# Kernel optimization log

Hardware: AMD Instinct MI355X
Metric: run time of the kernel (lower is better)

The kernel has to match this reference:

```python
"""One inference step (1 layer) of a hybrid decoder with parallel head groups (Hymba-style).

The layer reads one RMS-normalised input and applies a single combined input projection. Its columns are
partitioned between two mixers:
  A: RetNet multi-scale retention (8 heads, chunkwise-recurrent form, per-head RMS norm, swish gate)
  B: sliding-window (128) grouped-query softmax attention (8 q heads, 2 kv heads) with learned per-head
     sinks, QK-norm and ALiBi, computed in banded 128-query blocks.
The two mixer outputs are concatenated and passed through one output projection, followed by a residual
connection. Then pre-RMSNorm, a squared-ReLU MLP (4*D_MODEL) and another residual.

Inputs:
  x_prompt     (BATCH, SEQ, D_MODEL)              prompt tokens at positions 0..SEQ-1
  x_sample     (DEC_BATCH, DEC_SEQ, D_MODEL)      decode tokens at positions PAST_LEN..PAST_LEN+DEC_SEQ-1
  state_ret    (DEC_BATCH, N_RET_HEADS, HEAD_DIM, HEAD_DIM)  retention state after PAST_LEN tokens
  cache_swa_k  (DEC_BATCH, min(WINDOW,PAST_LEN), N_SWA_KV, HEAD_DIM)  last window keys (post QK-norm)
  cache_swa_v  (DEC_BATCH, min(WINDOW,PAST_LEN), N_SWA_KV, HEAD_DIM)  last window values
  weights: norm_mix_gain (D), w_in (D, IN_WIDTH), q_norm_gain (HEAD_DIM), k_norm_gain (HEAD_DIM),
           attn_sinks (N_SWA_HEADS), w_out (MIX_WIDTH, D), norm_ffn_gain (D), w_up (D, D_FF), w_down (D_FF, D)

Returns the tuple:
  (y_prompt (BATCH,SEQ,D), y_sample (DEC_BATCH,DEC_SEQ,D),
   state_ret_prompt (BATCH,H_R,HD,HD), cache_swa_k_prompt (BATCH,WINDOW,KV,HD), cache_swa_v_prompt (BATCH,WINDOW,KV,HD),
   state_ret_sample (DEC_BATCH,H_R,HD,HD), cache_swa_k_sample (DEC_BATCH,Wb,KV,HD), cache_swa_v_sample (DEC_BATCH,Wb,KV,HD))
"""
import jax, jax.numpy as jnp
from jax import lax
import numpy as np

D_MODEL = 1024
BATCH = 8
SEQ = 2048
DEPTH = 1
DEC_BATCH = 128
DEC_SEQ = 8
PAST_LEN = 16384

HEAD_DIM = 64
N_RET_HEADS = 8
RET_WIDTH = N_RET_HEADS * HEAD_DIM
N_SWA_HEADS = 8
N_SWA_KV = 2
SWA_GROUP = N_SWA_HEADS // N_SWA_KV
SWA_WIDTH = N_SWA_HEADS * HEAD_DIM
SWA_KV_WIDTH = N_SWA_KV * HEAD_DIM
MIX_WIDTH = RET_WIDTH + SWA_WIDTH
IN_WIDTH = 4 * RET_WIDTH + SWA_WIDTH + 2 * SWA_KV_WIDTH
D_FF = 4 * D_MODEL
WINDOW = 128
RET_CHUNK = 128
EPS = 1e-6
NEG_INF = -1e30


def rms_norm(x, gain=None):
    xf = x.astype(jnp.float32)
    y = xf * lax.rsqrt(jnp.mean(xf * xf, axis=-1, keepdims=True) + EPS)
    if gain is not None:
        y = y * gain.astype(jnp.float32)
    return y.astype(x.dtype)


def retention_log_decay():
    return jnp.log(1.0 - 2.0 ** (-5.0 - jnp.arange(N_RET_HEADS, dtype=jnp.float32)))


def alibi_slopes():
    return 2.0 ** (-8.0 * jnp.arange(1, N_SWA_HEADS + 1, dtype=jnp.float32) / N_SWA_HEADS)


def retention(q, k, v, s0, chunk):
    """Chunkwise-recurrent retention. q,k,v: (B,T,H,D); s0: (B,H,D,D). Exact per-token causal."""
    b, t, h, d = q.shape
    n = t // chunk
    dt = q.dtype
    log_g = retention_log_decay()
    idx = jnp.arange(chunk, dtype=jnp.float32)
    diff = idx[:, None] - idx[None, :]
    intra = jnp.where(diff >= 0, jnp.exp(log_g[:, None, None] * jnp.maximum(diff, 0.0)), 0.0).astype(dt)
    q_decay = jnp.exp(log_g[:, None] * (idx + 1.0)).astype(dt)
    k_decay = jnp.exp(log_g[:, None] * (chunk - 1.0 - idx)).astype(dt)
    s_decay = jnp.exp(log_g * chunk).astype(dt)
    k = k * (d ** -0.5)

    def to_chunks(a):
        return a.reshape(b, n, chunk, h, a.shape[-1]).transpose(1, 0, 3, 2, 4)

    qc, kc, vc = to_chunks(q), to_chunks(k), to_chunks(v)

    def step(s, inp):
        qi, ki, vi = inp
        scores = jnp.einsum('bhld,bhmd->bhlm', qi, ki) * intra
        o = (jnp.einsum('bhlm,bhme->bhle', scores, vi)
             + jnp.einsum('bhld,bhde->bhle', qi * q_decay[..., None], s))
        s = s * s_decay[:, None, None] + jnp.einsum('bhld,bhle->bhde', ki * k_decay[..., None], vi)
        return s, o

    s, o = lax.scan(step, s0.astype(dt), (qc, kc, vc))
    o = o.transpose(1, 0, 3, 2, 4).reshape(b, t, h, v.shape[-1])
    return o, s


def sink_softmax(scores, sinks):
    """scores (..., KV, G, Q, S) float32; sinks (H,). Softmax with an extra per-head sink logit, sink column dropped."""
    sink = sinks.astype(jnp.float32).reshape(N_SWA_KV, SWA_GROUP)[:, :, None, None]
    sink_col = jnp.broadcast_to(sink, scores.shape[:-1] + (1,))
    p = jax.nn.softmax(jnp.concatenate([scores, sink_col], axis=-1), axis=-1)
    return p[..., :-1]


def swa_prompt(q, k, v, sinks):
    """Banded sliding-window GQA. q (B,T,H,D); k,v (B,T,KV,D). Each 128-query block reads its own and the previous block."""
    b, t, h, d = q.shape
    w = WINDOW
    n = t // w
    qb = q.reshape(b, n, w, N_SWA_KV, SWA_GROUP, d)
    kb = k.reshape(b, n, w, N_SWA_KV, d)
    vb = v.reshape(b, n, w, N_SWA_KV, d)
    pad = jnp.zeros_like(kb[:, :1])
    kk = jnp.concatenate([jnp.concatenate([pad, kb[:, :-1]], axis=1), kb], axis=2)
    vv = jnp.concatenate([jnp.concatenate([pad.astype(vb.dtype), vb[:, :-1]], axis=1), vb], axis=2)
    i = jnp.arange(w)[:, None]
    j = jnp.arange(2 * w)[None, :]
    dist = w + i - j
    key_pos = jnp.arange(n)[:, None, None] * w - w + j[None]
    valid = (dist >= 0)[None] & (dist < w)[None] & (key_pos >= 0)
    slopes = alibi_slopes().reshape(N_SWA_KV, SWA_GROUP)[:, :, None, None]
    scores = jnp.einsum('bnqkgd,bnskd->bnkgqs', qb, kk).astype(jnp.float32) * (d ** -0.5)
    scores = scores - slopes * dist.astype(jnp.float32)
    scores = jnp.where(valid[None, :, None, None], scores, NEG_INF)
    probs = sink_softmax(scores, sinks).astype(v.dtype)
    out = jnp.einsum('bnkgqs,bnskd->bnqkgd', probs, vv)
    return out.reshape(b, t, h * d)


def swa_sample(q, k, v, kbuf, vbuf, sinks):
    """Decode sliding-window GQA over the window buffer plus the new tokens."""
    b, t, h, d = q.shape
    wb = kbuf.shape[1]
    kk = jnp.concatenate([kbuf.astype(k.dtype), k], axis=1)
    vv = jnp.concatenate([vbuf.astype(v.dtype), v], axis=1)
    i = jnp.arange(t)[:, None]
    j = jnp.arange(wb + t)[None, :]
    dist = wb + i - j
    valid = (dist >= 0) & (dist < WINDOW)
    slopes = alibi_slopes().reshape(N_SWA_KV, SWA_GROUP)[:, :, None, None]
    qg = q.reshape(b, t, N_SWA_KV, SWA_GROUP, d)
    scores = jnp.einsum('bqkgd,bskd->bkgqs', qg, kk).astype(jnp.float32) * (d ** -0.5)
    scores = scores - slopes * dist.astype(jnp.float32)
    scores = jnp.where(valid, scores, NEG_INF)
    probs = sink_softmax(scores, sinks).astype(v.dtype)
    out = jnp.einsum('bkgqs,bskd->bqkgd', probs, vv).reshape(b, t, h * d)
    return out, kk[:, -wb:], vv[:, -wb:]


def decoder_layer(x, ret_state, win_k, win_v, norm_mix_gain, w_in, q_norm_gain, k_norm_gain,
                  attn_sinks, w_out, norm_ffn_gain, w_up, w_down):
    b, t, _ = x.shape
    hn = rms_norm(x, norm_mix_gain)
    proj = hn @ w_in
    cuts = np.cumsum([RET_WIDTH] * 4 + [SWA_WIDTH, SWA_KV_WIDTH]).tolist()
    q_r, k_r, v_r, g_r, q_s, k_s, v_s = jnp.split(proj, cuts, axis=-1)

    q_r = q_r.reshape(b, t, N_RET_HEADS, HEAD_DIM)
    k_r = k_r.reshape(b, t, N_RET_HEADS, HEAD_DIM)
    v_r = v_r.reshape(b, t, N_RET_HEADS, HEAD_DIM)
    if ret_state is None:
        ret_state = jnp.zeros((b, N_RET_HEADS, HEAD_DIM, HEAD_DIM), x.dtype)
    chunk = RET_CHUNK if t % RET_CHUNK == 0 else t
    o_r, new_ret = retention(q_r, k_r, v_r, ret_state, chunk)
    o_r = rms_norm(o_r).reshape(b, t, RET_WIDTH) * jax.nn.silu(g_r)

    q_s = rms_norm(q_s.reshape(b, t, N_SWA_HEADS, HEAD_DIM), q_norm_gain)
    k_s = rms_norm(k_s.reshape(b, t, N_SWA_KV, HEAD_DIM), k_norm_gain)
    v_s = v_s.reshape(b, t, N_SWA_KV, HEAD_DIM)
    if win_k is None:
        o_s = swa_prompt(q_s, k_s, v_s, attn_sinks)
        new_k, new_v = k_s[:, -WINDOW:], v_s[:, -WINDOW:]
    else:
        o_s, new_k, new_v = swa_sample(q_s, k_s, v_s, win_k, win_v, attn_sinks)

    h = x + jnp.concatenate([o_r, o_s], axis=-1) @ w_out
    hf = rms_norm(h, norm_ffn_gain)
    h = h + jnp.square(jax.nn.relu(hf @ w_up)) @ w_down
    return h, new_ret, new_k, new_v


def setup_inputs(seed: int = 0) -> dict:
    key = jax.random.key(seed)
    ks = jax.random.split(key, 14)
    wb = min(WINDOW, PAST_LEN)
    f32 = jnp.float32
    return {
        "x_prompt": jax.random.normal(ks[0], (BATCH, SEQ, D_MODEL), f32),
        "x_sample": jax.random.normal(ks[1], (DEC_BATCH, DEC_SEQ, D_MODEL), f32),
        "state_ret": 0.5 * jax.random.normal(ks[2], (DEC_BATCH, N_RET_HEADS, HEAD_DIM, HEAD_DIM), f32),
        "cache_swa_k": jax.random.normal(ks[3], (DEC_BATCH, wb, N_SWA_KV, HEAD_DIM), f32),
        "cache_swa_v": jax.random.normal(ks[4], (DEC_BATCH, wb, N_SWA_KV, HEAD_DIM), f32),
        "norm_mix_gain": 1.0 + 0.02 * jax.random.normal(ks[5], (D_MODEL,), f32),
        "w_in": jax.random.normal(ks[6], (D_MODEL, IN_WIDTH), f32) * D_MODEL ** -0.5,
        "q_norm_gain": 1.0 + 0.02 * jax.random.normal(ks[7], (HEAD_DIM,), f32),
        "k_norm_gain": 1.0 + 0.02 * jax.random.normal(ks[8], (HEAD_DIM,), f32),
        "attn_sinks": jax.random.normal(ks[9], (N_SWA_HEADS,), f32),
        "w_out": jax.random.normal(ks[10], (MIX_WIDTH, D_MODEL), f32) * MIX_WIDTH ** -0.5,
        "norm_ffn_gain": 1.0 + 0.02 * jax.random.normal(ks[11], (D_MODEL,), f32),
        "w_up": jax.random.normal(ks[12], (D_MODEL, D_FF), f32) * D_MODEL ** -0.5,
        "w_down": jax.random.normal(ks[13], (D_FF, D_MODEL), f32) * D_FF ** -0.5,
    }


def reference(x_prompt, x_sample, state_ret, cache_swa_k, cache_swa_v, norm_mix_gain, w_in,
              q_norm_gain, k_norm_gain, attn_sinks, w_out, norm_ffn_gain, w_up, w_down):
    y_prompt, y_sample = x_prompt, x_sample
    for _ in range(DEPTH):
        y_prompt, ret_p, k_p, v_p = decoder_layer(
            y_prompt, None, None, None, norm_mix_gain, w_in, q_norm_gain, k_norm_gain,
            attn_sinks, w_out, norm_ffn_gain, w_up, w_down)
        y_sample, ret_s, k_s, v_s = decoder_layer(
            y_sample, state_ret, cache_swa_k, cache_swa_v, norm_mix_gain, w_in, q_norm_gain,
            k_norm_gain, attn_sinks, w_out, norm_ffn_gain, w_up, w_down)
    return (y_prompt, y_sample, ret_p, k_p, v_p, ret_s, k_s, v_s)
```

## Files before the change

### kernel.hip

```cpp
#include <hip/hip_runtime.h>
#include <hip/hip_cooperative_groups.h>
#include <cstdio>
#include <cstdint>
namespace cg = cooperative_groups;
namespace pg8 {
#define PG8_LAS __attribute__((address_space(3)))
typedef unsigned short bf16_t;
typedef short bf16x8 __attribute__((ext_vector_type(8)));
typedef float f32x4 __attribute__((ext_vector_type(4)));
typedef unsigned u32x4 __attribute__((ext_vector_type(4)));
constexpr int BM = 256, BK = 64, HALF = 128, HTB = HALF * BK * 2  , STAGE_BYTES = 8 * HTB, NXCD = 8, WGM = 8;

__host__ __device__ __forceinline__ int lds_byte(int r, int c) { const int st = (r >> 4) * 2 + (c >> 5), rr = r & 15, cc = c & 31, ob = rr * 64 + cc * 2; return st * 1024 + (ob ^ (((ob >> 9) & 1) << 5)); }
__host__ __device__ __forceinline__ void stage_rc(int b, int& R, int& C) { const int st = b / 1024, sb = b % 1024, swz = sb ^ (((sb >> 9) & 1) << 5); R = (st >> 1) * 16 + swz / 64; C = (st & 1) * 32 + (swz % 64) / 2; }
__host__ __device__ __forceinline__ int perm32(int rho) { const int n = rho >> 4, i = rho & 15; return 8 * (i >> 2) + 4 * n + (i & 3); }

struct Unit { int pm, pn; };
struct Gemm { const bf16_t* A; const bf16_t* Bt; int M, N, K; };

struct StaticOrder {
    int nM, nN, nwg, G, c;
    __host__ __device__ void init(int M, int N, int G_, int c_) { nM = M / BM; nN = N / BM; nwg = nM * nN; G = G_; c = c_; }
    __host__ __device__ bool next(int i, Unit& u) const {
        const long L = (long)i * G + c; if (L >= nwg) return false;
        int wgid = (int)L; { const int q = nwg / NXCD, r = nwg % NXCD, xcd = wgid % NXCD, off = wgid / NXCD; wgid = (xcd < r ? xcd * (q + 1) : r * (q + 1) + (xcd - r) * q) + off; }
        const int nig = WGM * nN, gid = wgid / nig, fm = gid * WGM, gsz = (nM - fm) < WGM ? (nM - fm) : WGM;
        u.pm = fm + ((wgid % nig) % gsz); u.pn = (wgid % nig) / gsz; return true;
    }
    __device__ __forceinline__ void a_ready(const Unit&) const {}
    __device__ __forceinline__ void done(const Unit&) const {}
};

__device__ __forceinline__ unsigned cvt_pk_bf16(float lo, float hi) { unsigned r; asm volatile("v_cvt_pk_bf16_f32 %0, %1, %2" : "=v"(r) : "v"(lo), "v"(hi)); return r; }
typedef float f32x2 __attribute__((ext_vector_type(2)));
typedef unsigned u32x2 __attribute__((ext_vector_type(2)));
constexpr int MROWS_PROMPT = 16384;
constexpr float RMS_EPS = 1e-6f;

template <int MODE> struct EpiBf16 {
    static constexpr bool PERM = true, AFTER_DRAIN = false;
    bf16_t* O; int ldc; const float* rowss;
    __device__ __forceinline__ void operator()(const f32x4 (&acc)[2][2][4][2], const Unit& u, int wr, int wc, int fr, int fq) const {
        const int row0 = u.pm * BM + wr * 64 + fr, col0 = u.pn * BM + wc * 32 + 8 * fq;
#pragma unroll
        for (int ai = 0; ai < 2; ++ai)
#pragma unroll
            for (int m = 0; m < 4; ++m) {
                const int row = row0 + ai * HALF + m * 16;
                float sc = 1.f;
                if (MODE == 1) sc = __builtin_amdgcn_rsqf(rowss[row] * (1.0f / 1024.0f) + RMS_EPS);
                bf16_t* rowp = O + (size_t)row * ldc + col0;
#pragma unroll
                for (int bj = 0; bj < 2; ++bj) {
                    f32x4 v0 = acc[ai][bj][m][0], v1 = acc[ai][bj][m][1];
                    if (MODE == 1) {
                        v0 = v0 * sc; v1 = v1 * sc;
#pragma unroll
                        for (int e = 0; e < 4; ++e) { const float a = fmaxf(v0[e], 0.f), b = fmaxf(v1[e], 0.f); v0[e] = a * a; v1[e] = b * b; }
                    }
                    u32x4 w; w.x = cvt_pk_bf16(v0[0], v0[1]); w.y = cvt_pk_bf16(v0[2], v0[3]); w.z = cvt_pk_bf16(v1[0], v1[1]); w.w = cvt_pk_bf16(v1[2], v1[3]);
                    *(u32x4*)(rowp + bj * HALF) = w;
                }
            }
    }
};

struct EpiRes {
    static constexpr bool PERM = false, AFTER_DRAIN = false;
    const float* xp; const float* xs; float* out; bf16_t* hb; float* rowss;
    __device__ __forceinline__ void operator()(const f32x4 (&acc)[2][2][4][2], const Unit& u, int wr, int wc, int fr, int fq) const {
        const int row0 = u.pm * BM + wr * 64 + fr, col0 = u.pn * BM + wc * 32 + 4 * fq;
#pragma unroll
        for (int ai = 0; ai < 2; ++ai)
#pragma unroll
            for (int m = 0; m < 4; ++m) {
                const int row = row0 + ai * HALF + m * 16;
                const float* xrow = (row < MROWS_PROMPT) ? xp + (size_t)row * 1024 : xs + (size_t)(row - MROWS_PROMPT) * 1024;
                float ss = 0.f;
#pragma unroll
                for (int bj = 0; bj < 2; ++bj)
#pragma unroll
                    for (int n = 0; n < 2; ++n) {
                        const int col = col0 + bj * HALF + n * 16;
                        const f32x4 h = *(const f32x4*)(xrow + col) + acc[ai][bj][m][n];
                        *(f32x4*)(out + (size_t)row * 1024 + col) = h;
                        ss += (h[0] * h[0] + h[1] * h[1]) + (h[2] * h[2] + h[3] * h[3]);
                        u32x2 w; w.x = cvt_pk_bf16(h[0], h[1]); w.y = cvt_pk_bf16(h[2], h[3]);
                        *(u32x2*)(hb + (size_t)row * 1024 + col) = w;
                    }
                ss += __shfl_xor(ss, 16); ss += __shfl_xor(ss, 32);
                if (fq == 0) __hip_atomic_fetch_add(rowss + row, ss, __ATOMIC_RELAXED, __HIP_MEMORY_SCOPE_AGENT);
            }
    }
};

struct EpiDown {
    static constexpr bool PERM = false, AFTER_DRAIN = false;
    float* out;
    __device__ __forceinline__ void operator()(const f32x4 (&acc)[2][2][4][2], const Unit& u, int wr, int wc, int fr, int fq) const {
        const int row0 = u.pm * BM + wr * 64 + fr, col0 = u.pn * BM + wc * 32 + 4 * fq;
#pragma unroll
        for (int ai = 0; ai < 2; ++ai)
#pragma unroll
            for (int m = 0; m < 4; ++m) {
                float* orow = out + (size_t)(row0 + ai * HALF + m * 16) * 1024 + col0;
#pragma unroll
                for (int bj = 0; bj < 2; ++bj)
#pragma unroll
                    for (int n = 0; n < 2; ++n) { float* p = orow + bj * HALF + n * 16; *(f32x4*)p = *(const f32x4*)p + acc[ai][bj][m][n]; }
            }
    }
};
template <class Epi, class Sched, bool ALIGN_EPI = false, bool SP2 = false>
__device__ __forceinline__ void gemm_phase(PG8_LAS unsigned char* lds, const Gemm g, const Sched& S, const Epi& E) {
    const int tid = threadIdx.x, wid = __builtin_amdgcn_readfirstlane(tid >> 6), lane = tid & 63, wr = wid >> 2, wc = wid & 3, fr = lane & 15, fq = lane >> 4;
    const int K = g.K, nt = K / BK;
    unsigned voffA[2], voffB[2];
#pragma unroll
    for (int i = 0; i < 2; ++i) { int R, C; stage_rc(tid * 16 + i * 8192, R, C); const int Rb = Epi::PERM ? ((R & ~31) + perm32(R & 31)) : R;
        voffA[i] = (unsigned)(R * K + C) * 2u; voffB[i] = (unsigned)(Rb * K + C) * 2u; }
    const size_t kstep = (size_t)(BK * 2);
    const size_t hstep = (size_t)HALF * K * 2;
    const size_t tstep = 2 * hstep;
    const unsigned ldsw = (unsigned)wid * 1024u;
    const int aoff = lds_byte(wr * 64 + fr, fq * 8), boff = lds_byte(wc * 32 + fr, fq * 8);
#define PG8_SA(b, h) (((b) * 2 + (h)) * HTB)
#define PG8_SB(b, h) ((4 + (b) * 2 + (h)) * HTB)
#define PG8_STAGE(bufoff, gbase, voff) do { _Pragma("unroll") for (int _i = 0; _i < 2; ++_i) \
        __builtin_amdgcn_global_load_lds((const unsigned*)((const char*)(gbase) + (voff)[_i]), (PG8_LAS unsigned*)(lds + (bufoff) + ldsw + _i * 8192), 16, 0, 0); } while (0)
#define PG8_LDA(dst, b, h) do { _Pragma("unroll") for (int m = 0; m < 4; ++m) _Pragma("unroll") for (int k = 0; k < 2; ++k) dst[m][k] = *(const PG8_LAS bf16x8*)(lds + PG8_SA(b, h) + aoff + m * 2048 + k * 1024); } while (0)
#define PG8_LDB(dst, b, h) do { _Pragma("unroll") for (int n = 0; n < 2; ++n) _Pragma("unroll") for (int k = 0; k < 2; ++k) dst[n][k] = *(const PG8_LAS bf16x8*)(lds + PG8_SB(b, h) + boff + n * 2048 + k * 1024); } while (0)
#define PG8_MMA(ai, bj, At, Bt) do { __builtin_amdgcn_s_setprio(1); _Pragma("unroll") for (int m = 0; m < 4; ++m) _Pragma("unroll") for (int n = 0; n < 2; ++n) _Pragma("unroll") for (int k = 0; k < 2; ++k) \
        acc[ai][bj][m][n] = __builtin_amdgcn_mfma_f32_16x16x32_bf16(Bt[n][k], At[m][k], acc[ai][bj][m][n], 0, 0, 0); __builtin_amdgcn_s_setprio(0); } while (0)
#define PG8_WAIT_V(n) asm volatile("s_waitcnt vmcnt(" #n ")" ::: "memory")
#define PG8_WAIT_L(n) asm volatile("s_waitcnt lgkmcnt(" #n ")" ::: "memory")
#define PG8_BAR __builtin_amdgcn_s_barrier()
#define PG8_SCHED __builtin_amdgcn_sched_barrier(0)
    Unit cur, nxt; int ui = 0;
    if (!S.next(0, cur)) return;
    f32x4 acc[2][2][4][2];
#pragma unroll
    for (int a = 0; a < 2; ++a)
#pragma unroll
        for (int b = 0; b < 2; ++b)
#pragma unroll
            for (int m = 0; m < 4; ++m)
#pragma unroll
                for (int n = 0; n < 2; ++n) acc[a][b][m][n] = (f32x4){0.f, 0.f, 0.f, 0.f};
    bf16x8 At[4][2], B0[2][2], B1[2][2];
    const char* cA = (const char*)g.A + (size_t)cur.pm * tstep; const char* cB = (const char*)g.Bt + (size_t)cur.pn * tstep;
    S.a_ready(cur);
    if constexpr (SP2) {
        PG8_STAGE(PG8_SB(0, 0), cB, voffB); PG8_STAGE(PG8_SB(0, 1), cB + hstep, voffB); PG8_STAGE(PG8_SA(0, 0), cA, voffA); PG8_STAGE(PG8_SA(0, 1), cA + hstep, voffA);
        if (wr == 1) PG8_BAR;
        PG8_WAIT_V(2); PG8_BAR;
        PG8_STAGE(PG8_SB(1, 0), cB + kstep, voffB); PG8_STAGE(PG8_SA(1, 0), cA + kstep, voffA); PG8_STAGE(PG8_SB(1, 1), cB + hstep + kstep, voffB);
        PG8_WAIT_V(6); PG8_BAR;
    } else {
        PG8_STAGE(PG8_SB(0, 0), cB, voffB); PG8_STAGE(PG8_SA(0, 0), cA, voffA); PG8_STAGE(PG8_SB(0, 1), cB + hstep, voffB); PG8_STAGE(PG8_SA(0, 1), cA + hstep, voffA);
        if (wr == 1) PG8_BAR;
        PG8_WAIT_V(4); PG8_BAR;
        PG8_STAGE(PG8_SB(1, 0), cB + kstep, voffB); PG8_STAGE(PG8_SA(1, 0), cA + kstep, voffA); PG8_STAGE(PG8_SB(1, 1), cB + hstep + kstep, voffB);
        PG8_WAIT_V(6); PG8_BAR;
    }
    for (;;) {
        const bool has_next = S.next(ui + 1, nxt);
        const char* nA = has_next ? (const char*)g.A + (size_t)nxt.pm * tstep : cA; const char* nB = has_next ? (const char*)g.Bt + (size_t)nxt.pn * tstep : cB;
        for (int t = 0; t < nt; t += 2) {
            const bool last = (t == nt - 2);
            const char* a1 = cA + (size_t)(t + 1) * kstep;
            const char* a2 = last ? nA : cA + (size_t)(t + 2) * kstep; const char* b2 = last ? nB : cB + (size_t)(t + 2) * kstep;
            const char* a3 = a2 + kstep; const char* b3 = b2 + kstep;
            if (last && has_next) S.a_ready(nxt);
            if constexpr (SP2) {
            PG8_LDB(B0, 0, 0); PG8_LDB(B1, 0, 1); PG8_SCHED; PG8_LDA(At, 0, 0); PG8_STAGE(PG8_SA(1, 1), a1 + hstep, voffA);
            PG8_WAIT_V(8); PG8_WAIT_L(0); PG8_BAR; PG8_MMA(0, 0, At, B0); PG8_MMA(0, 1, At, B1); PG8_BAR; PG8_SCHED;
            PG8_LDA(At, 0, 1); PG8_STAGE(PG8_SB(0, 0), b2, voffB); PG8_STAGE(PG8_SB(0, 1), b2 + hstep, voffB); PG8_STAGE(PG8_SA(0, 0), a2, voffA);
            PG8_WAIT_V(8); PG8_WAIT_L(0); PG8_BAR; PG8_MMA(1, 0, At, B0); PG8_MMA(1, 1, At, B1); PG8_BAR; PG8_SCHED;
            PG8_LDB(B0, 1, 0); PG8_LDB(B1, 1, 1); PG8_SCHED; PG8_LDA(At, 1, 0); PG8_STAGE(PG8_SA(0, 1), a2 + hstep, voffA);
            PG8_WAIT_V(8); PG8_WAIT_L(0); PG8_BAR; PG8_MMA(0, 0, At, B0); PG8_MMA(0, 1, At, B1); PG8_BAR; PG8_SCHED;
            PG8_LDA(At, 1, 1); PG8_STAGE(PG8_SB(1, 0), b3, voffB); PG8_STAGE(PG8_SB(1, 1), b3 + hstep, voffB); PG8_STAGE(PG8_SA(1, 0), a3, voffA);
            PG8_WAIT_V(8); PG8_WAIT_L(0); PG8_BAR; PG8_MMA(1, 0, At, B0); PG8_MMA(1, 1, At, B1); PG8_BAR; PG8_SCHED;
            } else {
            PG8_LDB(B0, 0, 0); PG8_SCHED; PG8_LDA(At, 0, 0); PG8_STAGE(PG8_SA(1, 1), a1 + hstep, voffA);
            PG8_WAIT_L(8); PG8_BAR; PG8_WAIT_L(0); PG8_MMA(0, 0, At, B0); PG8_BAR; PG8_SCHED;
            PG8_LDB(B1, 0, 1); PG8_STAGE(PG8_SB(0, 0), b2, voffB);
            PG8_BAR; PG8_WAIT_L(0); PG8_MMA(0, 1, At, B1); PG8_BAR;
            PG8_LDA(At, 0, 1); PG8_STAGE(PG8_SA(0, 0), a2, voffA);
            PG8_BAR; PG8_WAIT_L(0); PG8_MMA(1, 0, At, B0); PG8_BAR; PG8_SCHED;
            PG8_STAGE(PG8_SB(0, 1), b2 + hstep, voffB);
            PG8_WAIT_V(6); PG8_BAR; PG8_MMA(1, 1, At, B1); PG8_BAR;
            PG8_LDB(B0, 1, 0); PG8_SCHED; PG8_LDA(At, 1, 0); PG8_STAGE(PG8_SA(0, 1), a2 + hstep, voffA);
            PG8_WAIT_L(8); PG8_BAR; PG8_WAIT_L(0); PG8_MMA(0, 0, At, B0); PG8_BAR; PG8_SCHED;
            PG8_LDB(B1, 1, 1); PG8_STAGE(PG8_SB(1, 0), b3, voffB);
            PG8_BAR; PG8_WAIT_L(0); PG8_MMA(0, 1, At, B1); PG8_BAR;
            PG8_LDA(At, 1, 1); PG8_STAGE(PG8_SA(1, 0), a3, voffA);
            PG8_BAR; PG8_WAIT_L(0); PG8_MMA(1, 0, At, B0); PG8_BAR; PG8_SCHED;
            PG8_STAGE(PG8_SB(1, 1), b3 + hstep, voffB);
            PG8_WAIT_V(6); PG8_BAR; PG8_MMA(1, 1, At, B1); PG8_BAR;
            }
        }
        if constexpr (ALIGN_EPI) { if (wr == 0) PG8_BAR; }
        if constexpr (!Epi::AFTER_DRAIN) { E(acc, cur, wr, wc, fr, fq); S.done(cur); }
        if (!has_next) break;
#pragma unroll
        for (int a = 0; a < 2; ++a)
#pragma unroll
            for (int b = 0; b < 2; ++b)
#pragma unroll
                for (int m = 0; m < 4; ++m)
#pragma unroll
                    for (int n = 0; n < 2; ++n) acc[a][b][m][n] = (f32x4){0.f, 0.f, 0.f, 0.f};
        cur = nxt; cA = nA; cB = nB; ++ui;
        if constexpr (ALIGN_EPI) { if (wr == 1) PG8_BAR; }
    }
    PG8_WAIT_V(0);
    if constexpr (!ALIGN_EPI) { if (wr == 0) PG8_BAR; }
    PG8_BAR;
    if constexpr (Epi::AFTER_DRAIN) { E.fused(acc, cur, wr, wc, fr, fq, lds, wid, lane); S.done(cur); }
#undef PG8_SA
#undef PG8_SB
#undef PG8_STAGE
#undef PG8_LDA
#undef PG8_LDB
#undef PG8_MMA
#undef PG8_WAIT_V
#undef PG8_WAIT_L
#undef PG8_BAR
#undef PG8_SCHED
}
}
#define LAS __attribute__((address_space(3)))
typedef unsigned short bf16_t;
typedef short bf16x8 __attribute__((ext_vector_type(8)));
typedef float f32x4 __attribute__((ext_vector_type(4)));
typedef unsigned u32x4 __attribute__((ext_vector_type(4)));
typedef unsigned u32x2 __attribute__((ext_vector_type(2)));
typedef LAS unsigned char lds8;

constexpr int D = 1024, INW = 2816, FF = 4096;
constexpr int MP = 16384, MS = 1024, M = MP + MS;
constexpr int C_QR = 0, C_KR = 512, C_VR = 1024, C_GR = 1536, C_QS = 2048, C_KS = 2560, C_VS = 2688;
constexpr size_t O_RETP = 17825792, O_KP = 18087936, O_VP = 18219008, O_RETS = 18350080, O_KS = 22544384, O_VS = 24641536;
constexpr size_t MiB = 1u << 20;
constexpr size_t WS_CTL = 0, WS_WIN = 1 * MiB, WS_WOUT = 7 * MiB, WS_WUP = 9 * MiB, WS_WDN = 17 * MiB;
constexpr size_t WS_XN = 25 * MiB;
constexpr size_t WS_PROJ = 59 * MiB;
constexpr size_t WS_MIX = 153 * MiB;
constexpr size_t WS_U = 59 * MiB;
constexpr size_t WS_UST = 196 * MiB;
constexpr size_t WS_BAR = 131072;
constexpr int LDS_BYTES = 147456;
constexpr float EPS = 1e-6f, LOG2E = 1.4426950408889634f;

__device__ __forceinline__ unsigned pkbf(float lo, float hi) { return pg8::cvt_pk_bf16(lo, hi); }
__device__ __forceinline__ float bflo(unsigned u) { return __uint_as_float(u << 16); }
__device__ __forceinline__ float bfhi(unsigned u) { return __uint_as_float(u & 0xffff0000u); }
__device__ __forceinline__ float bf2f(bf16_t h) { return __uint_as_float((unsigned)h << 16); }
__device__ __forceinline__ void unpack8(const u32x4 v, float (&f)[8]) { f[0] = bflo(v.x); f[1] = bfhi(v.x); f[2] = bflo(v.y); f[3] = bfhi(v.y); f[4] = bflo(v.z); f[5] = bfhi(v.z); f[6] = bflo(v.w); f[7] = bfhi(v.w); }
__device__ __forceinline__ u32x4 pack8(const float (&f)[8]) { u32x4 o; o.x = pkbf(f[0], f[1]); o.y = pkbf(f[2], f[3]); o.z = pkbf(f[4], f[5]); o.w = pkbf(f[6], f[7]); return o; }
__device__ __forceinline__ bf16x8 ldsr128(const lds8* p) { return *(const LAS bf16x8*)p; }
__device__ __forceinline__ void ldsw128(lds8* p, u32x4 v) { *(LAS u32x4*)p = v; }
__device__ __forceinline__ void ldsw64(lds8* p, u32x2 v) { *(LAS u32x2*)p = v; }
__device__ __forceinline__ void ldsw16(lds8* p, unsigned v) { *(LAS unsigned short*)p = (unsigned short)v; }
__device__ __forceinline__ f32x4 mfma16(bf16x8 a, bf16x8 b, f32x4 c) { return __builtin_amdgcn_mfma_f32_16x16x32_bf16(a, b, c, 0, 0, 0); }
__device__ __forceinline__ float wave_sum(float v) {
#pragma unroll
    for (int o = 1; o < 64; o <<= 1) v += __shfl_xor(v, o);
    return v;
}
__device__ __forceinline__ float wave_max(float v) {
#pragma unroll
    for (int o = 1; o < 64; o <<= 1) v = fmaxf(v, __shfl_xor(v, o));
    return v;
}
__device__ __forceinline__ float ex2(float x) { return __builtin_amdgcn_exp2f(x); }

__device__ __forceinline__ void transpose_item(const float* __restrict__ W, int K, int N, bf16_t* __restrict__ WT, const float* __restrict__ gain, LAS float* scr, int item, int lane) {
    const int nblk = N / 32, kb = item / nblk, nb = item % nblk, k0 = 64 * kb, n0 = 32 * nb;
#pragma unroll 8
    for (int i = 0; i < 32; ++i) { const int kk = 2 * i + (lane >> 5); const float g = gain ? gain[k0 + kk] : 1.f; scr[kk * 33 + (lane & 31)] = W[(size_t)(k0 + kk) * N + n0 + (lane & 31)] * g; }
    asm volatile("s_waitcnt lgkmcnt(0)" ::: "memory");
    const int c = lane & 7;
#pragma unroll
    for (int j = 0; j < 4; ++j) { const int n = (lane >> 3) + 8 * j; const LAS float* s = scr + (8 * c) * 33 + n;
        u32x4 o; o.x = pkbf(s[0 * 33], s[1 * 33]); o.y = pkbf(s[2 * 33], s[3 * 33]); o.z = pkbf(s[4 * 33], s[5 * 33]); o.w = pkbf(s[6 * 33], s[7 * 33]);
        *(u32x4*)(WT + (size_t)(n0 + n) * K + k0 + 8 * c) = o; }
    asm volatile("s_waitcnt lgkmcnt(0)" ::: "memory");
}
__device__ __forceinline__ void rms_row_to_bf16(const float* __restrict__ xrow, const float* __restrict__ gain, bf16_t* __restrict__ orow, int lane) {
    const f32x4* xr = (const f32x4*)xrow + lane; const f32x4* gr = (const f32x4*)gain + lane;
    f32x4 v[4]; float s = 0.f;
#pragma unroll
    for (int j = 0; j < 4; ++j) { v[j] = xr[64 * j]; s += (v[j].x * v[j].x + v[j].y * v[j].y) + (v[j].z * v[j].z + v[j].w * v[j].w); }
    const float rstd = 1.0f / sqrtf(wave_sum(s) * (1.f / D) + EPS);
    u32x2* o8 = (u32x2*)orow + lane;
#pragma unroll
    for (int j = 0; j < 4; ++j) { const f32x4 g = gr[64 * j]; u32x2 o; o.x = pkbf(v[j].x * rstd * g.x, v[j].y * rstd * g.y); o.y = pkbf(v[j].z * rstd * g.z, v[j].w * rstd * g.w); o8[64 * j] = o; }
}

__device__ __forceinline__ void swa_prompt_item(lds8* lds, const bf16_t* __restrict__ proj, bf16_t* __restrict__ mix, float* __restrict__ out,
                                                const float* __restrict__ qg, const float* __restrict__ kg, const float* __restrict__ sinks, int b, int n, int kvh, int h0, int nh) {
    const int tid = threadIdx.x, lane = tid & 63, w = __builtin_amdgcn_readfirstlane(tid >> 6), r = lane & 15, q = lane >> 4;
    constexpr int KS = 0, KSTR = 144, VT = 36864, VSTR = 528, QS = 70656, QSTR = 144, PS = 89088, PSTR = 336, PWAVE = 5376;
    const size_t rowb = (size_t)b * 2048;
    for (int idx = tid; idx < 2048; idx += 512) {
        const int row = idx >> 3, seg = idx & 7, t = (n - 1) * 128 + row;
        float kf[8]; u32x4 vr = (u32x4){0u, 0u, 0u, 0u};
        if (t >= 0) { const bf16_t* p = proj + (rowb + t) * INW + C_KS + kvh * 64 + seg * 8; const u32x4 kr = *(const u32x4*)p; vr = *(const u32x4*)(p + 128); unpack8(kr, kf); }
        else {
#pragma unroll
            for (int e = 0; e < 8; ++e) kf[e] = 0.f; }
        float ss = 0.f;
#pragma unroll
        for (int e = 0; e < 8; ++e) ss += kf[e] * kf[e];
        ss += __shfl_xor(ss, 1); ss += __shfl_xor(ss, 2); ss += __shfl_xor(ss, 4);
        const float rstd = 1.0f / sqrtf(ss * (1.f / 64.f) + EPS);
#pragma unroll
        for (int e = 0; e < 8; ++e) kf[e] *= rstd * kg[seg * 8 + e];
        ldsw128(lds + KS + row * KSTR + seg * 16, pack8(kf));
        lds8* vt = lds + VT + (seg * 8) * VSTR + row * 2;
        ldsw16(vt + 0 * VSTR, vr.x & 0xffffu); ldsw16(vt + 1 * VSTR, vr.x >> 16); ldsw16(vt + 2 * VSTR, vr.y & 0xffffu); ldsw16(vt + 3 * VSTR, vr.y >> 16);
        ldsw16(vt + 4 * VSTR, vr.z & 0xffffu); ldsw16(vt + 5 * VSTR, vr.z >> 16); ldsw16(vt + 6 * VSTR, vr.w & 0xffffu); ldsw16(vt + 7 * VSTR, vr.w >> 16);
        if (n == 15 && h0 == 0 && row >= 128) {
            const size_t dst = ((size_t)(b * 128 + row - 128) * 2 + kvh) * 64 + seg * 8;
            float vf[8]; unpack8(vr, vf);
            *(f32x4*)(out + O_KP + dst) = (f32x4){kf[0], kf[1], kf[2], kf[3]}; *(f32x4*)(out + O_KP + dst + 4) = (f32x4){kf[4], kf[5], kf[6], kf[7]};
            *(f32x4*)(out + O_VP + dst) = (f32x4){vf[0], vf[1], vf[2], vf[3]}; *(f32x4*)(out + O_VP + dst + 4) = (f32x4){vf[4], vf[5], vf[6], vf[7]};
        }
    }
    for (int hh = h0; hh < h0 + nh; ++hh) {
        const int head = kvh * 4 + hh;
        __syncthreads();
        for (int idx = tid; idx < 1024; idx += 512) {
            const int row = idx >> 3, seg = idx & 7;
            const bf16_t* p = proj + (rowb + n * 128 + row) * INW + C_QS + head * 64 + seg * 8;
            float qf[8]; unpack8(*(const u32x4*)p, qf);
            float ss = 0.f;
#pragma unroll
            for (int e = 0; e < 8; ++e) ss += qf[e] * qf[e];
            ss += __shfl_xor(ss, 1); ss += __shfl_xor(ss, 2); ss += __shfl_xor(ss, 4);
            const float rstd = (0.125f * LOG2E) / sqrtf(ss * (1.f / 64.f) + EPS);
#pragma unroll
            for (int e = 0; e < 8; ++e) qf[e] *= rstd * qg[seg * 8 + e];
            ldsw128(lds + QS + row * QSTR + seg * 16, pack8(qf));
        }
        __syncthreads();
        const float slope2 = exp2f(-(float)(head + 1)) * LOG2E, sink2 = sinks[head] * LOG2E;
        const bf16x8 yq0 = ldsr128(lds + QS + (16 * w + r) * QSTR + 16 * q), yq1 = ldsr128(lds + QS + (16 * w + r) * QSTR + 16 * q + 64);
        f32x4 sc[9];
#pragma unroll
        for (int j = 0; j < 9; ++j) {
            const lds8* kp = lds + KS + (16 * (w + j) + r) * KSTR + 16 * q;
            sc[j] = mfma16(ldsr128(kp), yq0, (f32x4){0.f, 0.f, 0.f, 0.f});
            sc[j] = mfma16(ldsr128(kp + 64), yq1, sc[j]);
        }
        const int qi = 16 * w + r;
        float mx = sink2;
#pragma unroll
        for (int j = 0; j < 9; ++j)
#pragma unroll
            for (int i = 0; i < 4; ++i) {
                const int key = 16 * (w + j) + 4 * q + i, dist = 128 + qi - key;
                const bool valid = (dist >= 0) && (dist < 128) && (n > 0 || key >= 128);
                const float v = valid ? sc[j][i] - slope2 * (float)dist : -1e30f;
                sc[j][i] = v; mx = fmaxf(mx, v);
            }
        mx = fmaxf(mx, __shfl_xor(mx, 16)); mx = fmaxf(mx, __shfl_xor(mx, 32));
        float sum = 0.f;
#pragma unroll
        for (int j = 0; j < 9; ++j)
#pragma unroll
            for (int i = 0; i < 4; ++i) { const float p = ex2(sc[j][i] - mx); sc[j][i] = p; sum += p; }
        sum += __shfl_xor(sum, 16); sum += __shfl_xor(sum, 32);
        const float inv = 1.0f / (sum + ex2(sink2 - mx));
        lds8* pw = lds + PS + w * PWAVE + r * PSTR;
#pragma unroll
        for (int j = 0; j < 9; ++j) { const int slot = j + (w & 1); u32x2 v; v.x = pkbf(sc[j][0] * inv, sc[j][1] * inv); v.y = pkbf(sc[j][2] * inv, sc[j][3] * inv); ldsw64(pw + (slot * 16 + 4 * q) * 2, v); }
        { const int zs = (w & 1) ? 0 : 9; ldsw64(pw + (zs * 16 + 4 * q) * 2, (u32x2){0u, 0u}); }
        f32x4 o[4];
#pragma unroll
        for (int et = 0; et < 4; ++et) o[et] = (f32x4){0.f, 0.f, 0.f, 0.f};
        const int s0 = 16 * (w & ~1);
#pragma unroll
        for (int ks = 0; ks < 5; ++ks) {
            const bf16x8 yp = ldsr128(pw + (32 * ks + 8 * q) * 2);
#pragma unroll
            for (int et = 0; et < 4; ++et) o[et] = mfma16(ldsr128(lds + VT + (16 * et + r) * VSTR + (s0 + 32 * ks + 8 * q) * 2), yp, o[et]);
        }
        bf16_t* op = mix + (rowb + n * 128 + qi) * 1024 + 512 + head * 64 + 4 * q;
#pragma unroll
        for (int et = 0; et < 4; ++et) { u32x2 v; v.x = pkbf(o[et][0], o[et][1]); v.y = pkbf(o[et][2], o[et][3]); *(u32x2*)(op + 16 * et) = v; }
    }
    __syncthreads();
}

constexpr int RQ = 0, RK = 18432, RVT = 36864, RKD = 54272, RP = 71680, RST = 106496, RSTR = 144, TSTR = 272;
__device__ __forceinline__ void ret_stage(lds8* lds, const bf16_t* __restrict__ proj, size_t rowbase, int h, float lg2, bool full) {
    const int tid = threadIdx.x;
    for (int idx = tid; idx < 1024; idx += 512) {
        const int row = idx >> 3, seg = idx & 7;
        const bf16_t* p = proj + (rowbase + row) * INW + h * 64 + seg * 8;
        const u32x4 kr = *(const u32x4*)(p + C_KR), vr = *(const u32x4*)(p + C_VR);
// ... 196 lines not shown
#pragma unroll
        for (int d = 0; d < 64; ++d) S[d] = sp[d * 64];
        {
            const int l = lane >> 3, m = lane & 7; float dot = 0.f;
#pragma unroll 16
            for (int d = 0; d < 64; ++d) dot += qf[l * 64 + d] * kf[m * 64 + d];
            scl[lane] = (m <= l) ? dot * exp2f(lg2 * (float)(l - m)) : 0.f;
        }
#pragma unroll
        for (int l = 0; l < 8; ++l) {
            float cross = 0.f, intra = 0.f;
#pragma unroll
            for (int d = 0; d < 64; ++d) cross += qf[l * 64 + d] * S[d];
#pragma unroll
            for (int m = 0; m < 8; ++m) intra += scl[l * 8 + m] * v[m];
            const float o = intra + exp2f(lg2 * (float)(l + 1)) * cross;
            const float ss = wave_sum(o * o);
            const float rstd = 1.0f / sqrtf(ss * (1.f / 64.f) + EPS);
            const float gl = gg[l], sil = gl / (1.f + __expf(-gl));
            mix[(Rs + l) * 1024 + h * 64 + lane] = (bf16_t)(pkbf(o * rstd * sil, 0.f) & 0xffffu);
        }
        const float g8 = exp2f(lg2 * 8.f);
        float vk[8];
#pragma unroll
        for (int m = 0; m < 8; ++m) vk[m] = v[m] * exp2f(lg2 * (float)(7 - m));
        float* op = out + O_RETS + ((size_t)(b * 8 + h) * 64) * 64 + lane;
#pragma unroll
        for (int d = 0; d < 64; ++d) {
            float acc = S[d] * g8;
#pragma unroll
            for (int m = 0; m < 8; ++m) acc += kf[m * 64 + d] * vk[m];
            op[d * 64] = acc;
        }
    }
    __syncthreads();
}

#define XB_TMO      128
#define XB_XCNT(j)  (256  + 64 * (j))
#define XB_XSUB(j)  (1280 + 64 * (j))
#define XB_XGEN(j)  (2304 + 64 * (j))
#define XB_TOP      3328
#define XB_TOPGEN   3392
#define XCD_BAR_WORDS 3456
#define XB_SPIN_CAP (1u << 18)

__device__ __forceinline__ unsigned xb_ld(unsigned* p)              { return __hip_atomic_load(p, __ATOMIC_RELAXED, __HIP_MEMORY_SCOPE_AGENT); }
__device__ __forceinline__ unsigned xb_add(unsigned* p, unsigned v) { return __hip_atomic_fetch_add(p, v, __ATOMIC_RELAXED, __HIP_MEMORY_SCOPE_AGENT); }
__device__ __forceinline__ unsigned xb_xcc_id() { return (unsigned)__builtin_amdgcn_s_getreg((3 << 11) | 20) & 0xFu; }
#define XB_SPIN(cond, bar) do { unsigned _sp = 0; while (cond) { __builtin_amdgcn_s_sleep(1); \
    if ((++_sp & 255u) == 0u) { if (xb_ld(&(bar)[XB_TMO])) break; if (_sp > XB_SPIN_CAP) { atomicAdd(&(bar)[XB_TMO], 1u); break; } } } } while (0)

struct XcdBarrier {
    unsigned* bar; unsigned x;
    volatile LAS unsigned* st;
};

__device__ __forceinline__ XcdBarrier xcd_barrier_post(unsigned* bar, volatile LAS unsigned* st) {
    XcdBarrier b; b.bar = bar; b.x = xb_xcc_id(); b.st = st;
    if (threadIdx.x == 0) (void)xb_add(&bar[XB_XCNT(b.x)], 1u);
    return b;
}
__device__ __forceinline__ void xcd_barrier_complete(unsigned* bar, unsigned x, unsigned& nloc, unsigned& nx) {
    const unsigned G = gridDim.x * gridDim.y * gridDim.z;
    unsigned sum, cnt, mine, sp = 0u;
    for (;;) {
        sum = 0u; cnt = 0u; mine = 0u;
#pragma unroll
        for (unsigned j = 0; j < 16; ++j) { const unsigned c = xb_ld(&bar[XB_XCNT(j)]); sum += c; cnt += (c > 0u) ? 1u : 0u; mine = (j == x) ? c : mine; }
        if (sum == G) break;
        __builtin_amdgcn_s_sleep(1);
        if ((++sp & 255u) == 0u) { if (xb_ld(&bar[XB_TMO])) break; if (sp > XB_SPIN_CAP) { atomicAdd(&bar[XB_TMO], 1u); break; } }
    }
    nloc = mine > 0u ? mine : 1u; nx = cnt > 0u ? cnt : 1u;
}

__device__ __forceinline__ void xcd_barrier(const XcdBarrier& b) {
    asm volatile("s_waitcnt vmcnt(0)" ::: "memory");
    __syncthreads();
    if (threadIdx.x == 0) {
        unsigned* bar = b.bar;
        __builtin_amdgcn_s_waitcnt(0);
        unsigned nloc = b.st[0], nx = b.st[1];
        if (nloc == 0u) { xcd_barrier_complete(bar, b.x, nloc, nx); b.st[0] = nloc; b.st[1] = nx; }
        const unsigned old = xb_add(&bar[XB_XSUB(b.x)], 1u);
        const unsigned gen = old / nloc;
        if (old + 1u == (gen + 1u) * nloc) {
            __builtin_amdgcn_fence(__ATOMIC_RELEASE, "agent");
            asm volatile("s_waitcnt vmcnt(0)" ::: "memory");
            const unsigned og = xb_add(&bar[XB_TOP], 1u);
            const unsigned tg = og / nx;
            if (og + 1u == (tg + 1u) * nx) xb_add(&bar[XB_TOPGEN], 1u);
            else XB_SPIN(xb_ld(&bar[XB_TOPGEN]) == tg, bar);
            __builtin_amdgcn_fence(__ATOMIC_ACQUIRE, "agent");
            xb_add(&bar[XB_XGEN(b.x)], 1u);
            asm volatile("s_waitcnt vmcnt(0)" ::: "memory");
        } else {
            XB_SPIN(xb_ld(&bar[XB_XGEN(b.x)]) == gen, bar);
            __builtin_amdgcn_fence(__ATOMIC_ACQUIRE, "agent");
            asm volatile("s_waitcnt vmcnt(0)" ::: "memory");
        }
    }
    __syncthreads();
}

struct Args { const float* in[14]; float* out; unsigned char* ws; };
#ifndef PHM
#define PHM 0x7f
#endif
constexpr int SWA_HS = 2;
constexpr int NI_SWA = 8 * 16 * 2 * (4 / SWA_HS), NI_U = 8 * 8 * 15, NI_SMP = 128, NI_A = NI_SWA + NI_U + NI_SMP;

typedef const __attribute__((address_space(4))) Args* kargs_t;
__device__ __forceinline__ kargs_t argp() { kargs_t p = (kargs_t)__builtin_amdgcn_kernarg_segment_ptr(); asm volatile("" : "+s"(p)); return p; }

__global__ void __launch_bounds__(512, 2) fwd_kernel(Args a_unused) {
    extern __shared__ __attribute__((aligned(16))) unsigned char lds_raw[];
    lds8* lds = (lds8*)lds_raw;
    cg::grid_group grid = cg::this_grid();
    const int tid = threadIdx.x, lane = tid & 63, wave = __builtin_amdgcn_readfirstlane(tid >> 6);
    const int G = gridDim.x, bid = blockIdx.x;
    volatile LAS unsigned* bst = (volatile LAS unsigned*)(lds + LDS_BYTES - 64);
    if (tid < 2) bst[tid] = 0u;
    { kargs_t ap = argp(); unsigned* bw = (unsigned*)(ap->ws + WS_BAR); if (bid == 0) for (int i = tid; i < XCD_BAR_WORDS; i += 512) bw[i] = 0u; }
    __syncthreads();

    if (PHM & 1) {
        kargs_t ap = argp(); unsigned char* ws = ap->ws;
        LAS float* scr = (LAS float*)(lds + wave * 16384);
        const int gw = bid * 8 + wave, NGW = G * 8;
        constexpr int I_IN = (D / 64) * (INW / 32), I_OUT = (D / 64) * (D / 32), I_UP = (D / 64) * (FF / 32), I_DN = (FF / 64) * (D / 32);
        for (int it = gw; it < I_IN + I_OUT + I_UP + I_DN; it += NGW) {
            int r = it;
            if (r < I_IN) { transpose_item(ap->in[6], D, INW, (bf16_t*)(ws + WS_WIN), nullptr, scr, r, lane); continue; } r -= I_IN;
            if (r < I_OUT) { transpose_item(ap->in[10], D, D, (bf16_t*)(ws + WS_WOUT), nullptr, scr, r, lane); continue; } r -= I_OUT;
            if (r < I_UP) { transpose_item(ap->in[12], D, FF, (bf16_t*)(ws + WS_WUP), ap->in[11], scr, r, lane); continue; } r -= I_UP;
            transpose_item(ap->in[13], FF, D, (bf16_t*)(ws + WS_WDN), nullptr, scr, r, lane);
        }
        const float* x_prompt = ap->in[0]; const float* x_sample = ap->in[1]; const float* g_mix = ap->in[5];
        bf16_t* XN = (bf16_t*)(ws + WS_XN);
        for (int m = gw; m < M; m += NGW) {
            const float* xr = (m < MP) ? x_prompt + (size_t)m * D : x_sample + (size_t)(m - MP) * D;
            rms_row_to_bf16(xr, g_mix, XN + (size_t)m * D, lane);
        }
        float* rowss = (float*)(ws + WS_CTL);
        for (int i = bid * 512 + tid; i < M; i += G * 512) rowss[i] = 0.f;
    }
    grid.sync();
    XcdBarrier bar; { kargs_t ap = argp(); bar = xcd_barrier_post((unsigned*)(ap->ws + WS_BAR), bst); }
#define GSYNC() xcd_barrier(bar)

    if (PHM & 2) {
        kargs_t ap = argp(); unsigned char* ws = ap->ws;
        pg8::Gemm g{(const bf16_t*)(ws + WS_XN), (const bf16_t*)(ws + WS_WIN), M, INW, D}; pg8::StaticOrder S; S.init(M, INW, G, bid);
        pg8::EpiBf16<0> E{(bf16_t*)(ws + WS_PROJ), INW, nullptr};
        pg8::gemm_phase<pg8::EpiBf16<0>, pg8::StaticOrder, true, true>(lds, g, S, E);
    }
    GSYNC();

#ifdef DUPA
    for (int rep = 0; rep < 2; ++rep) { if (rep) GSYNC();
#endif
    if (PHM & 4) for (int it = bid; it < NI_A; it += G) {
        kargs_t ap = argp(); unsigned char* ws = ap->ws;
        const bf16_t* PROJ = (const bf16_t*)(ws + WS_PROJ);
        if (it < NI_SWA) {
            constexpr int HP = 4 / SWA_HS;
            const int hp = it % HP, kvh = (it / HP) & 1, n = (it / (2 * HP)) & 15, b = it / (32 * HP);
            swa_prompt_item(lds, PROJ, (bf16_t*)(ws + WS_MIX), ap->out, ap->in[7], ap->in[8], ap->in[9], b, n, kvh, hp * SWA_HS, SWA_HS);
        } else if (it < NI_SWA + NI_U) {
            const int r = it - NI_SWA, c = r % 15, h = (r / 15) & 7, b = r / 120;
            ret_u_item(lds, PROJ, (float*)(ws + WS_UST), b, h, c);
        } else {
            sample_item(lds, PROJ, (bf16_t*)(ws + WS_MIX), ap->out, ap->in[2], ap->in[3], ap->in[4], ap->in[7], ap->in[8], ap->in[9], it - NI_SWA - NI_U);
        }
    }
#ifdef DUPA
    }
#endif
    GSYNC();

#ifdef DUPB
    for (int rep = 0; rep < 2; ++rep) { if (rep) GSYNC();
#endif
    if (PHM & 8) for (int it = bid; it < 256; it += G) {
        kargs_t ap = argp(); unsigned char* ws = ap->ws;
        ret_item(lds, (const bf16_t*)(ws + WS_PROJ), (bf16_t*)(ws + WS_MIX), (const float*)(ws + WS_UST), ap->out, it >> 5, (it >> 2) & 7, it & 3);
    }
#ifdef DUPB
    }
#endif
#ifdef XSYNC
    for (int rep = 0; rep < XSYNC; ++rep) GSYNC();
#endif
    GSYNC();

    if (PHM & 16) {
        kargs_t ap = argp(); unsigned char* ws = ap->ws;
        pg8::Gemm g{(const bf16_t*)(ws + WS_MIX), (const bf16_t*)(ws + WS_WOUT), M, D, D}; pg8::StaticOrder S; S.init(M, D, G, bid);
        pg8::EpiRes E{ap->in[0], ap->in[1], ap->out, (bf16_t*)(ws + WS_XN), (float*)(ws + WS_CTL)};
        pg8::gemm_phase<pg8::EpiRes, pg8::StaticOrder, true, true>(lds, g, S, E);
    }
    GSYNC();

    if (PHM & 32) {
        kargs_t ap = argp(); unsigned char* ws = ap->ws;
        pg8::Gemm g{(const bf16_t*)(ws + WS_XN), (const bf16_t*)(ws + WS_WUP), M, FF, D}; pg8::StaticOrder S; S.init(M, FF, G, bid);
        pg8::EpiBf16<1> E{(bf16_t*)(ws + WS_U), FF, (const float*)(ws + WS_CTL)};
        pg8::gemm_phase<pg8::EpiBf16<1>, pg8::StaticOrder, true, true>(lds, g, S, E);
    }
    GSYNC();

    if (PHM & 64) {
        kargs_t ap = argp(); unsigned char* ws = ap->ws;
        pg8::Gemm g{(const bf16_t*)(ws + WS_U), (const bf16_t*)(ws + WS_WDN), M, D, FF}; pg8::StaticOrder S; S.init(M, D, G, bid);
        pg8::EpiDown E{ap->out};
        pg8::gemm_phase<pg8::EpiDown, pg8::StaticOrder, true, true>(lds, g, S, E);
    }
}

extern "C" void kernel_launch(void* const* d_in, const int* in_sizes, int n_in, void* d_out, int out_size, void* d_ws, size_t ws_size, hipStream_t stream) {
    static int grid = 0;
    if (grid == 0) {
        int dev = 0, cus = 0, per_cu = 0;
        (void)hipGetDevice(&dev);
        (void)hipDeviceGetAttribute(&cus, hipDeviceAttributeMultiprocessorCount, dev);
        if (hipFuncSetAttribute((const void*)fwd_kernel, hipFuncAttributeMaxDynamicSharedMemorySize, LDS_BYTES) != hipSuccess) fprintf(stderr, "kernel_launch: hipFuncSetAttribute failed\n");
        if (hipOccupancyMaxActiveBlocksPerMultiprocessor(&per_cu, (const void*)fwd_kernel, 512, LDS_BYTES) != hipSuccess || per_cu < 1) per_cu = 1;
        (void)hipGetLastError();
        if (cus <= 0) cus = 256;
        grid = cus * per_cu;
    }
    Args a{};
    for (int i = 0; i < 14; ++i) a.in[i] = (const float*)d_in[i];
    a.out = (float*)d_out; a.ws = (unsigned char*)d_ws;
    void* params[] = {&a};
    hipError_t e = hipLaunchCooperativeKernel((const void*)fwd_kernel, dim3(grid), dim3(512), params, LDS_BYTES, stream);
    if (e != hipSuccess) fprintf(stderr, "kernel_launch: cooperative launch failed: %s (grid %d)\n", hipGetErrorString(e), grid);
}
```

Before: 798.3 us.

## Split-K the decode rows of the down-projection GEMM and reduce partials

Measured after the change: 757.1 us. -5.2%, faster.

```diff
diff --git a/kernel.hip b/kernel.hip
--- a/kernel.hip
+++ b/kernel.hip
@@ -15,17 +15,18 @@
 __host__ __device__ __forceinline__ void stage_rc(int b, int& R, int& C) { const int st = b / 1024, sb = b % 1024, swz = sb ^ (((sb >> 9) & 1) << 5); R = (st >> 1) * 16 + swz / 64; C = (st & 1) * 32 + (swz % 64) / 2; }
 __host__ __device__ __forceinline__ int perm32(int rho) { const int n = rho >> 4, i = rho & 15; return 8 * (i >> 2) + 4 * n + (i & 3); }
 
-struct Unit { int pm, pn; };
+struct Unit { int pm, pn, k0, nt; };
 struct Gemm { const bf16_t* A; const bf16_t* Bt; int M, N, K; };
 
 struct StaticOrder {
-    int nM, nN, nwg, G, c;
-    __host__ __device__ void init(int M, int N, int G_, int c_) { nM = M / BM; nN = N / BM; nwg = nM * nN; G = G_; c = c_; }
-    __host__ __device__ bool next(int i, Unit& u) const {
-        const long L = (long)i * G + c; if (L >= nwg) return false;
+    int nM, nN, nwg, G, c, ntk;
+    __host__ __device__ void init(int M, int N, int K, int G_, int c_) { nM = M / BM; nN = N / BM; nwg = nM * nN; G = G_; c = c_; ntk = K / BK; }
+    __host__ __device__ bool next(int i, Unit& u) const { return at((long)i * G + c, u); }
+    __host__ __device__ bool at(long L, Unit& u) const {
+        if (L < 0 || L >= nwg) return false;
         int wgid = (int)L; { const int q = nwg / NXCD, r = nwg % NXCD, xcd = wgid % NXCD, off = wgid / NXCD; wgid = (xcd < r ? xcd * (q + 1) : r * (q + 1) + (xcd - r) * q) + off; }
         const int nig = WGM * nN, gid = wgid / nig, fm = gid * WGM, gsz = (nM - fm) < WGM ? (nM - fm) : WGM;
-        u.pm = fm + ((wgid % nig) % gsz); u.pn = (wgid % nig) / gsz; return true;
+        u.pm = fm + ((wgid % nig) % gsz); u.pn = (wgid % nig) / gsz; u.k0 = 0; u.nt = ntk; return true;
     }
     __device__ __forceinline__ void a_ready(const Unit&) const {}
     __device__ __forceinline__ void done(const Unit&) const {}
@@ -94,27 +95,43 @@
     }
 };
 
+constexpr int DN_SLICES = 8, DN_UNITS = 16 * DN_SLICES;
+struct DownOrder {
+    StaticOrder so; int G, c;
+    __host__ __device__ void init(int K, int G_, int c_) { so.init(MROWS_PROMPT, 1024, K, G_, c_); G = G_; c = c_; }
+    __host__ __device__ bool next(int i, Unit& u) const {
+        const long L = (long)i * G + c;
+        if (L >= DN_UNITS) return so.at(L - DN_UNITS, u);
+        const int tile = (int)L / DN_SLICES, slice = (int)L % DN_SLICES;
+        u.pm = 64 + (tile >> 2); u.pn = tile & 3; u.k0 = slice * (4096 / DN_SLICES); u.nt = 64 / DN_SLICES; return true;
+    }
+    __device__ __forceinline__ void a_ready(const Unit&) const {}
+    __device__ __forceinline__ void done(const Unit&) const {}
+};
 struct EpiDown {
     static constexpr bool PERM = false, AFTER_DRAIN = false;
-    float* out;
+    float* out; float* part;
     __device__ __forceinline__ void operator()(const f32x4 (&acc)[2][2][4][2], const Unit& u, int wr, int wc, int fr, int fq) const {
         const int row0 = u.pm * BM + wr * 64 + fr, col0 = u.pn * BM + wc * 32 + 4 * fq;
+        const bool sl = u.pm >= 64;
+        float* base = sl ? part + ((size_t)(u.k0 / (4096 / DN_SLICES)) * 1024 - MROWS_PROMPT) * 1024 : out;
 #pragma unroll
         for (int ai = 0; ai < 2; ++ai)
 #pragma unroll
             for (int m = 0; m < 4; ++m) {
-                float* orow = out + (size_t)(row0 + ai * HALF + m * 16) * 1024 + col0;
+                float* orow = base + (size_t)(row0 + ai * HALF + m * 16) * 1024 + col0;
 #pragma unroll
                 for (int bj = 0; bj < 2; ++bj)
 #pragma unroll
-                    for (int n = 0; n < 2; ++n) { float* p = orow + bj * HALF + n * 16; *(f32x4*)p = *(const f32x4*)p + acc[ai][bj][m][n]; }
+                    for (int n = 0; n < 2; ++n) { float* p = orow + bj * HALF + n * 16; const f32x4 v = acc[ai][bj][m][n];
+                        if (sl) *(f32x4*)p = v; else *(f32x4*)p = *(const f32x4*)p + v; }
             }
     }
 };
 template <class Epi, class Sched, bool ALIGN_EPI = false, bool SP2 = false>
 __device__ __forceinline__ void gemm_phase(PG8_LAS unsigned char* lds, const Gemm g, const Sched& S, const Epi& E) {
     const int tid = threadIdx.x, wid = __builtin_amdgcn_readfirstlane(tid >> 6), lane = tid & 63, wr = wid >> 2, wc = wid & 3, fr = lane & 15, fq = lane >> 4;
-    const int K = g.K, nt = K / BK;
+    const int K = g.K;
     unsigned voffA[2], voffB[2];
 #pragma unroll
     for (int i = 0; i < 2; ++i) { int R, C; stage_rc(tid * 16 + i * 8192, R, C); const int Rb = Epi::PERM ? ((R & ~31) + perm32(R & 31)) : R;
@@ -148,7 +165,7 @@
 #pragma unroll
                 for (int n = 0; n < 2; ++n) acc[a][b][m][n] = (f32x4){0.f, 0.f, 0.f, 0.f};
     bf16x8 At[4][2], B0[2][2], B1[2][2];
-    const char* cA = (const char*)g.A + (size_t)cur.pm * tstep; const char* cB = (const char*)g.Bt + (size_t)cur.pn * tstep;
+    const char* cA = (const char*)g.A + (size_t)cur.pm * tstep + (size_t)cur.k0 * 2; const char* cB = (const char*)g.Bt + (size_t)cur.pn * tstep + (size_t)cur.k0 * 2;
     S.a_ready(cur);
     if constexpr (SP2) {
         PG8_STAGE(PG8_SB(0, 0), cB, voffB); PG8_STAGE(PG8_SB(0, 1), cB + hstep, voffB); PG8_STAGE(PG8_SA(0, 0), cA, voffA); PG8_STAGE(PG8_SA(0, 1), cA + hstep, voffA);
@@ -165,7 +182,8 @@
     }
     for (;;) {
         const bool has_next = S.next(ui + 1, nxt);
-        const char* nA = has_next ? (const char*)g.A + (size_t)nxt.pm * tstep : cA; const char* nB = has_next ? (const char*)g.Bt + (size_t)nxt.pn * tstep : cB;
+        const char* nA = has_next ? (const char*)g.A + (size_t)nxt.pm * tstep + (size_t)nxt.k0 * 2 : cA; const char* nB = has_next ? (const char*)g.Bt + (size_t)nxt.pn * tstep + (size_t)nxt.k0 * 2 : cB;
+        const int nt = cur.nt;
         for (int t = 0; t < nt; t += 2) {
             const bool last = (t == nt - 2);
             const char* a1 = cA + (size_t)(t + 1) * kstep;
@@ -249,6 +267,7 @@
 constexpr size_t WS_MIX = 153 * MiB;
 constexpr size_t WS_U = 59 * MiB;
 constexpr size_t WS_UST = 196 * MiB;
+constexpr size_t WS_PART = 212 * MiB;
 constexpr size_t WS_BAR = 131072;
 constexpr int LDS_BYTES = 147456;
 constexpr float EPS = 1e-6f, LOG2E = 1.4426950408889634f;
@@ -751,7 +770,7 @@
 
     if (PHM & 2) {
         kargs_t ap = argp(); unsigned char* ws = ap->ws;
-        pg8::Gemm g{(const bf16_t*)(ws + WS_XN), (const bf16_t*)(ws + WS_WIN), M, INW, D}; pg8::StaticOrder S; S.init(M, INW, G, bid);
+        pg8::Gemm g{(const bf16_t*)(ws + WS_XN), (const bf16_t*)(ws + WS_WIN), M, INW, D}; pg8::StaticOrder S; S.init(M, INW, D, G, bid);
         pg8::EpiBf16<0> E{(bf16_t*)(ws + WS_PROJ), INW, nullptr};
         pg8::gemm_phase<pg8::EpiBf16<0>, pg8::StaticOrder, true, true>(lds, g, S, E);
     }
@@ -796,7 +815,7 @@
 
     if (PHM & 16) {
         kargs_t ap = argp(); unsigned char* ws = ap->ws;
-        pg8::Gemm g{(const bf16_t*)(ws + WS_MIX), (const bf16_t*)(ws + WS_WOUT), M, D, D}; pg8::StaticOrder S; S.init(M, D, G, bid);
+        pg8::Gemm g{(const bf16_t*)(ws + WS_MIX), (const bf16_t*)(ws + WS_WOUT), M, D, D}; pg8::StaticOrder S; S.init(M, D, D, G, bid);
         pg8::EpiRes E{ap->in[0], ap->in[1], ap->out, (bf16_t*)(ws + WS_XN), (float*)(ws + WS_CTL)};
         pg8::gemm_phase<pg8::EpiRes, pg8::StaticOrder, true, true>(lds, g, S, E);
     }
@@ -804,7 +823,7 @@
 
     if (PHM & 32) {
         kargs_t ap = argp(); unsigned char* ws = ap->ws;
-        pg8::Gemm g{(const bf16_t*)(ws + WS_XN), (const bf16_t*)(ws + WS_WUP), M, FF, D}; pg8::StaticOrder S; S.init(M, FF, G, bid);
+        pg8::Gemm g{(const bf16_t*)(ws + WS_XN), (const bf16_t*)(ws + WS_WUP), M, FF, D}; pg8::StaticOrder S; S.init(M, FF, D, G, bid);
         pg8::EpiBf16<1> E{(bf16_t*)(ws + WS_U), FF, (const float*)(ws + WS_CTL)};
         pg8::gemm_phase<pg8::EpiBf16<1>, pg8::StaticOrder, true, true>(lds, g, S, E);
     }
@@ -812,9 +831,19 @@
 
     if (PHM & 64) {
         kargs_t ap = argp(); unsigned char* ws = ap->ws;
-        pg8::Gemm g{(const bf16_t*)(ws + WS_U), (const bf16_t*)(ws + WS_WDN), M, D, FF}; pg8::StaticOrder S; S.init(M, D, G, bid);
-        pg8::EpiDown E{ap->out};
-        pg8::gemm_phase<pg8::EpiDown, pg8::StaticOrder, true, true>(lds, g, S, E);
+        pg8::Gemm g{(const bf16_t*)(ws + WS_U), (const bf16_t*)(ws + WS_WDN), M, D, FF}; pg8::DownOrder S; S.init(FF, G, bid);
+        pg8::EpiDown E{ap->out, (float*)(ws + WS_PART)};
+        pg8::gemm_phase<pg8::EpiDown, pg8::DownOrder, true, true>(lds, g, S, E);
+    }
+    GSYNC();
+    if (PHM & 64) {
+        kargs_t ap = argp(); const f32x4* part = (const f32x4*)(ap->ws + WS_PART); f32x4* ys = (f32x4*)(ap->out + (size_t)MP * D);
+        for (int i = bid * 512 + tid; i < MS * D / 4; i += G * 512) {
+            f32x4 v = ys[i];
+#pragma unroll
+            for (int sidx = 0; sidx < pg8::DN_SLICES; ++sidx) v = v + part[(size_t)sidx * (MS * D / 4) + i];
+            ys[i] = v;
+        }
     }
 }
 
```
